# Kernel tuning notes

Measured on AMD Instinct MI355X. Metric: run time of the kernel, lower is better.

## Reference

```python
import math
import jax, jax.numpy as jnp
from jax import lax
import numpy as np

D_MODEL = 1024
BATCH = 4
SEQ = 8192
DEPTH = 1

N_HEADS = 16
HEAD_DIM = 64
N_KV_GROUPS = 4
HEADS_PER_GROUP = N_HEADS // N_KV_GROUPS
CMP_BLOCK = 32
CMP_STRIDE = 16
CMP_HIDDEN = 256
SEL_BLOCK = 64
N_SELECT = 16
WINDOW = 512
NSA_Q_BLOCK = 64
FORCE = 1e4
CONV_DIM = D_MODEL
CONV_WIDTH = 3
N_MEM = 256
MEM_HEADS = 4
MEM_HEAD_DIM = D_MODEL // MEM_HEADS
REL_BUCKETS = 32
REL_MAX_DIST = 128
D_FF = 2816
EPS = 1e-6
NEG = -1e30

NSA_WIDTH = N_HEADS * HEAD_DIM
KV_WIDTH = N_KV_GROUPS * HEAD_DIM
MEM_WIDTH = MEM_HEADS * MEM_HEAD_DIM
IN_SPLITS = (NSA_WIDTH, 6 * KV_WIDTH, 3 * N_HEADS, 3 * CONV_DIM, MEM_WIDTH, 3 * D_MODEL)
IN_WIDTH = NSA_WIDTH + 6 * KV_WIDTH + 3 * N_HEADS + 3 * CONV_DIM + MEM_WIDTH + 3 * D_MODEL


def rmsnorm(x, g):
    xf = x.astype(jnp.float32)
    y = xf * lax.rsqrt(jnp.mean(xf * xf, axis=-1, keepdims=True) + EPS)
    return (y * g.astype(jnp.float32)).astype(x.dtype)


def swiglu_ffn(h, w_in, w_out):
    a, b = jnp.split(h @ w_in, 2, axis=-1)
    return (jax.nn.silu(a) * b) @ w_out


def masked_softmax(s, valid):
    return jax.nn.softmax(jnp.where(valid, s.astype(jnp.float32), NEG), axis=-1)


def rel_bucket(dist):
    n = jnp.maximum(dist, 0)
    max_exact = REL_BUCKETS // 2
    nf = jnp.maximum(n, 1).astype(jnp.float32)
    large = max_exact + (jnp.log(nf / max_exact) / math.log(REL_MAX_DIST / max_exact)
                         * (REL_BUCKETS - max_exact)).astype(jnp.int32)
    large = jnp.minimum(large, REL_BUCKETS - 1)
    return jnp.where(n < max_exact, n, large)


def compress(kv, pe, w1, w2):
    b, s, g, d = kv.shape
    ratio = CMP_BLOCK // CMP_STRIDE
    n_chunks = s // CMP_STRIDE
    chunks = kv.reshape(b, n_chunks, CMP_STRIDE, g, d)
    blocks = jnp.concatenate([chunks[:, r:n_chunks - ratio + 1 + r] for r in range(ratio)], axis=2)
    blocks = blocks + pe[None, None, :, None, :]
    n_cmp = blocks.shape[1]
    flat = blocks.transpose(0, 1, 3, 2, 4).reshape(b, n_cmp, g, CMP_BLOCK * d)
    return jax.nn.silu(flat @ w1) @ w2


def cmp_to_sel_matrix(n_cmp, n_sel):
    cs = jnp.arange(n_cmp)[:, None] * CMP_STRIDE
    ss = jnp.arange(n_sel)[None, :] * SEL_BLOCK
    ov = jnp.maximum(jnp.minimum(cs + CMP_BLOCK, ss + SEL_BLOCK) - jnp.maximum(cs, ss), 0)
    return ov.astype(jnp.float32) / CMP_BLOCK


def nsa_attention(q, k_cmp, v_cmp, k_slc, v_slc, k_win, v_win, gates, rel_bias):
    b, s, h, d = q.shape
    g, r = N_KV_GROUPS, HEADS_PER_GROUP
    n_cmp = k_cmp.shape[1]
    n_sel = s // SEL_BLOCK
    top = min(N_SELECT, n_sel)
    scale = d ** -0.5
    qg = q.reshape(b, s, g, r, d)
    gg = gates.reshape(b, s, g, r, 3)
    bias_grk = rel_bias.reshape(REL_BUCKETS, g, r).transpose(1, 0, 2)
    sel_map = cmp_to_sel_matrix(n_cmp, n_sel)
    cmp_end = jnp.arange(n_cmp) * CMP_STRIDE + CMP_BLOCK - 1
    ks_blocks = k_slc.reshape(b, n_sel, SEL_BLOCK, g, d).transpose(0, 3, 1, 2, 4)
    vs_blocks = v_slc.reshape(b, n_sel, SEL_BLOCK, g, d).transpose(0, 3, 1, 2, 4)
    pad = ((0, 0), (WINDOW, 0), (0, 0), (0, 0))
    kw_pad = jnp.pad(k_win, pad)
    vw_pad = jnp.pad(v_win, pad)
    bi = jnp.arange(b)[:, None, None, None]
    gi = jnp.arange(g)[None, :, None, None]

    def dense_bias(dist):
        qn, kn = dist.shape
        return rel_bias[rel_bucket(dist)].reshape(qn, kn, g, r).transpose(2, 3, 0, 1)

    def block(i):
        s0 = i * NSA_Q_BLOCK
        t = s0 + jnp.arange(NSA_Q_BLOCK)
        qb = lax.dynamic_slice_in_dim(qg, s0, NSA_Q_BLOCK, axis=1)
        gb = lax.dynamic_slice_in_dim(gg, s0, NSA_Q_BLOCK, axis=1)
        valid_c = cmp_end[None, :] <= t[:, None]
        s_c = jnp.einsum('bqgrd,bcgd->bgrqc', qb, k_cmp) * scale + dense_bias(t[:, None] - cmp_end[None, :])
        p_c = masked_softmax(s_c, valid_c) * jnp.any(valid_c, axis=-1)[:, None].astype(jnp.float32)
        o_c = jnp.einsum('bgrqc,bcgd->bqgrd', p_c.astype(v_cmp.dtype), v_cmp)
        imp = jnp.einsum('bgrqc,cn->bgqn', p_c, sel_map)
        blk = jnp.arange(n_sel)[None, :]
        cur = (t // SEL_BLOCK)[:, None]
        valid_b = blk <= cur
        forced = (blk == 0) | (blk == cur) | (blk == cur - 1)
        score = jnp.where(valid_b, imp + jnp.where(forced, FORCE, 0.0), -FORCE)
        _, idx = lax.top_k(score, top)
        ks = ks_blocks[bi, gi, idx].reshape(b, g, NSA_Q_BLOCK, top * SEL_BLOCK, d)
        vs = vs_blocks[bi, gi, idx].reshape(b, g, NSA_Q_BLOCK, top * SEL_BLOCK, d)
        pos = (idx[..., None] * SEL_BLOCK + jnp.arange(SEL_BLOCK)).reshape(b, g, NSA_Q_BLOCK, top * SEL_BLOCK)
        dist_s = t[None, None, :, None] - pos
        bias_s = bias_grk[gi, rel_bucket(dist_s)].transpose(0, 1, 4, 2, 3)
        s_s = jnp.einsum('bqgrd,bgqtd->bgrqt', qb, ks) * scale + bias_s
        p_s = masked_softmax(s_s, (dist_s >= 0)[:, :, None])
        o_s = jnp.einsum('bgrqt,bgqtd->bqgrd', p_s.astype(vs.dtype), vs)
        kw = lax.dynamic_slice_in_dim(kw_pad, s0, NSA_Q_BLOCK + WINDOW, axis=1)
        vw = lax.dynamic_slice_in_dim(vw_pad, s0, NSA_Q_BLOCK + WINDOW, axis=1)
        kp = s0 - WINDOW + jnp.arange(NSA_Q_BLOCK + WINDOW)
        dist_w = t[:, None] - kp[None, :]
        valid_w = (kp[None, :] >= 0) & (dist_w >= 0) & (dist_w < WINDOW)
        s_w = jnp.einsum('bqgrd,bkgd->bgrqk', qb, kw) * scale + dense_bias(dist_w)
        p_w = masked_softmax(s_w, valid_w)
        o_w = jnp.einsum('bgrqk,bkgd->bqgrd', p_w.astype(vw.dtype), vw)
        return gb[..., 0:1] * o_c + gb[..., 1:2] * o_s + gb[..., 2:3] * o_w

    out = lax.map(block, jnp.arange(s // NSA_Q_BLOCK))
    return out.transpose(1, 0, 2, 3, 4, 5).reshape(b, s, h * d)


def short_gated_conv(conv_in, conv_w, conv_b):
    gate_b, gate_c, x_in = jnp.split(conv_in, 3, axis=-1)
    u = gate_c * x_in
    y = lax.conv_general_dilated(u, conv_w[:, None, :], window_strides=(1,),
                                 padding=((CONV_WIDTH - 1, 0),),
                                 dimension_numbers=('NWC', 'WIO', 'NWC'),
                                 feature_group_count=u.shape[-1])
    return gate_b * (y + conv_b)


def memory_attention(q_mem, mem, mem_norm_g, w_mem_kv, q_g, k_g):
    b, s, _ = q_mem.shape
    m = mem.shape[1]
    km, vm = jnp.split(rmsnorm(mem, mem_norm_g) @ w_mem_kv, 2, axis=-1)
    km = rmsnorm(km.reshape(b, m, MEM_HEADS, MEM_HEAD_DIM), k_g)
    vm = vm.reshape(b, m, MEM_HEADS, MEM_HEAD_DIM)
    qm = rmsnorm(q_mem.reshape(b, s, MEM_HEADS, MEM_HEAD_DIM), q_g)
    sm = jnp.einsum('bshd,bmhd->bhsm', qm, km) * MEM_HEAD_DIM ** -0.5
    pm = jax.nn.softmax(sm.astype(jnp.float32), axis=-1).astype(vm.dtype)
    return jnp.einsum('bhsm,bmhd->bshd', pm, vm).reshape(b, s, MEM_WIDTH)


def hybrid_layer(x, mem, ffn1_norm_g, ffn1_w_in, ffn1_w_out, mix_norm_g, w_in, q_norm_g, k_norm_g,
                 cmp_pe_k, cmp_w1_k, cmp_w2_k, cmp_pe_v, cmp_w1_v, cmp_w2_v, conv_w, conv_b,
                 mem_norm_g, w_mem_kv, mem_q_norm_g, mem_k_norm_g, w_out,
                 ffn2_norm_g, ffn2_w_in, ffn2_w_out, rel_bias):
    b, s, _ = x.shape
    x = x + 0.5 * swiglu_ffn(rmsnorm(x, ffn1_norm_g), ffn1_w_in, ffn1_w_out)
    h = rmsnorm(x, mix_norm_g)
    split_points = np.cumsum(IN_SPLITS)[:-1].tolist()
    q, kv, nsa_g, conv_in, q_mem, merge_g = jnp.split(h @ w_in, split_points, axis=-1)
    q = rmsnorm(q.reshape(b, s, N_HEADS, HEAD_DIM), q_norm_g)
    kc, vc, ks, vs, kw, vw = [t.reshape(b, s, N_KV_GROUPS, HEAD_DIM) for t in jnp.split(kv, 6, axis=-1)]
    k_cmp = rmsnorm(compress(kc, cmp_pe_k, cmp_w1_k, cmp_w2_k), k_norm_g)
    v_cmp = compress(vc, cmp_pe_v, cmp_w1_v, cmp_w2_v)
    gates = jax.nn.sigmoid(nsa_g.astype(jnp.float32)).astype(x.dtype).reshape(b, s, N_HEADS, 3)
    o_nsa = nsa_attention(q, k_cmp, v_cmp, rmsnorm(ks, k_norm_g), vs, rmsnorm(kw, k_norm_g), vw,
                          gates, rel_bias)
    o_conv = short_gated_conv(conv_in, conv_w, conv_b)
    o_mem = memory_attention(q_mem, mem, mem_norm_g, w_mem_kv, mem_q_norm_g, mem_k_norm_g)
    g_nsa, g_conv, g_mem = jnp.split(jax.nn.sigmoid(merge_g.astype(jnp.float32)).astype(x.dtype), 3, axis=-1)
    x = x + (g_nsa * o_nsa + g_conv * o_conv + g_mem * o_mem) @ w_out
    x = x + 0.5 * swiglu_ffn(rmsnorm(x, ffn2_norm_g), ffn2_w_in, ffn2_w_out)
    return x


def setup_inputs(seed: int = 0) -> dict:
    key = jax.random.key(seed)
    keys = iter(jax.random.split(key, 32))
    L = DEPTH

    def nrm(shape, scale):
        return jax.random.normal(next(keys), shape, jnp.float32) * scale

    def w(shape, fan_in):
        return nrm(shape, fan_in ** -0.5)

    def gain(shape):
        return 1.0 + nrm(shape, 0.05)

    return {
        "x": nrm((BATCH, SEQ, D_MODEL), 1.0),
        "mem": nrm((BATCH, N_MEM, D_MODEL), 1.0),
        "ffn1_norm_g": gain((L, D_MODEL)),
        "ffn1_w_in": w((L, D_MODEL, 2 * D_FF), D_MODEL),
        "ffn1_w_out": w((L, D_FF, D_MODEL), D_FF),
        "mix_norm_g": gain((L, D_MODEL)),
        "w_in": w((L, D_MODEL, IN_WIDTH), D_MODEL),
        "q_norm_g": gain((L, HEAD_DIM)),
        "k_norm_g": gain((L, HEAD_DIM)),
        "cmp_pe_k": nrm((L, CMP_BLOCK, HEAD_DIM), 0.1),
        "cmp_w1_k": w((L, CMP_BLOCK * HEAD_DIM, CMP_HIDDEN), CMP_BLOCK * HEAD_DIM),
        "cmp_w2_k": w((L, CMP_HIDDEN, HEAD_DIM), CMP_HIDDEN),
        "cmp_pe_v": nrm((L, CMP_BLOCK, HEAD_DIM), 0.1),
        "cmp_w1_v": w((L, CMP_BLOCK * HEAD_DIM, CMP_HIDDEN), CMP_BLOCK * HEAD_DIM),
        "cmp_w2_v": w((L, CMP_HIDDEN, HEAD_DIM), CMP_HIDDEN),
        "conv_w": w((L, CONV_WIDTH, CONV_DIM), CONV_WIDTH),
        "conv_b": nrm((L, CONV_DIM), 0.02),
        "mem_norm_g": gain((L, D_MODEL)),
        "w_mem_kv": w((L, D_MODEL, 2 * MEM_WIDTH), D_MODEL),
        "mem_q_norm_g": gain((L, MEM_HEAD_DIM)),
        "mem_k_norm_g": gain((L, MEM_HEAD_DIM)),
        "w_out": w((L, D_MODEL, D_MODEL), D_MODEL),
        "ffn2_norm_g": gain((L, D_MODEL)),
        "ffn2_w_in": w((L, D_MODEL, 2 * D_FF), D_MODEL),
        "ffn2_w_out": w((L, D_FF, D_MODEL), D_FF),
        "rel_bias": nrm((REL_BUCKETS, N_HEADS), 0.5),
    }

# ... rest of the reference not shown
```

## Files before the change

### kernel.hip

```cpp
#include <hip/hip_runtime.h>
#include <cstdio>
#include <cstdint>

__device__ __forceinline__ int lane_fresh() { int l; asm volatile("v_mbcnt_lo_u32_b32 %0, -1, 0\n\tv_mbcnt_hi_u32_b32 %0, -1, %0" : "=v"(l)); return l; }
namespace pg8 {
#define PG8_LAS __attribute__((address_space(3)))
typedef unsigned short bf16_t;
typedef short bf16x8 __attribute__((ext_vector_type(8)));
typedef float f32x4 __attribute__((ext_vector_type(4)));
typedef unsigned u32x4 __attribute__((ext_vector_type(4)));
typedef unsigned u32x2 __attribute__((ext_vector_type(2)));
constexpr int BM = 256, BK = 64, HALF = 128, HTB = HALF * BK * 2, STAGE_BYTES = 8 * HTB, NXCD = 8, WGM = 8;

__host__ __device__ __forceinline__ int lds_byte(int r, int c) { const int st = (r >> 4) * 2 + (c >> 5), rr = r & 15, cc = c & 31, ob = rr * 64 + cc * 2; return st * 1024 + (ob ^ (((ob >> 9) & 1) << 5)); }
__host__ __device__ __forceinline__ void stage_rc(int b, int& R, int& C) { const int st = b / 1024, sb = b % 1024, swz = sb ^ (((sb >> 9) & 1) << 5); R = (st >> 1) * 16 + swz / 64; C = (st & 1) * 32 + (swz % 64) / 2; }
__host__ __device__ __forceinline__ int perm32(int rho) { const int n = rho >> 4, i = rho & 15; return 8 * (i >> 2) + 4 * n + (i & 3); }

struct Unit { int pm, pn; };
struct Gemm { const bf16_t* A; const bf16_t* Bt; int M, N, K, lda; };

struct StaticOrder {
    int nM, nN, nwg, G, c;
    __host__ __device__ void init(int M, int N, int G_, int c_) { nM = M / BM; nN = N / BM; nwg = nM * nN; G = G_; c = c_; }
    __host__ __device__ bool next(int i, Unit& u) const {
// ... 197 lines not shown
__device__ __forceinline__ float bf2f(unsigned short v) { return __uint_as_float((unsigned)v << 16); }
__device__ __forceinline__ unsigned f2bf(float f) { unsigned u = __float_as_uint(f); return (u + 0x7fffu + ((u >> 16) & 1u)) >> 16; }
typedef __bf16 bf16x2v_t __attribute__((ext_vector_type(2))); typedef float f32x2v_t __attribute__((ext_vector_type(2)));
__device__ __forceinline__ unsigned pk2(float lo, float hi) { return __builtin_bit_cast(unsigned, __builtin_convertvector((f32x2v_t){lo, hi}, bf16x2v_t)); }
template <int CTRL> __device__ __forceinline__ float dppf(float x) { return __builtin_bit_cast(float, __builtin_amdgcn_mov_dpp(__builtin_bit_cast(int, x), CTRL, 0xf, 0xf, true)); }
__device__ __forceinline__ float xor16f(float x) { return __builtin_bit_cast(float, __builtin_amdgcn_ds_swizzle(__builtin_bit_cast(int, x), 0x401F)); }
__device__ __forceinline__ float half_lo(float x, float& hi_) { auto rr = __builtin_amdgcn_permlane32_swap(__float_as_uint(x), __float_as_uint(x), false, false); hi_ = __uint_as_float(rr[1]); return __uint_as_float(rr[0]); }
__device__ __forceinline__ float wave_sum(float v) {
    v += dppf<0xB1>(v); v += dppf<0x4E>(v); v += dppf<0x141>(v); v += dppf<0x140>(v); v += xor16f(v);
    float h; const float l = half_lo(v, h); return l + h;
}
__device__ __forceinline__ float wave_max(float v) {
    v = fmaxf(v, dppf<0xB1>(v)); v = fmaxf(v, dppf<0x4E>(v)); v = fmaxf(v, dppf<0x141>(v)); v = fmaxf(v, dppf<0x140>(v)); v = fmaxf(v, xor16f(v));
    float h; const float l = half_lo(v, h); return fmaxf(l, h);
}
__device__ __forceinline__ float fast_exp2(float x) { return __builtin_amdgcn_exp2f(x); }
__device__ __forceinline__ float fast_rcp(float x) { return __builtin_amdgcn_rcpf(x); }
__device__ __forceinline__ float sigmoidf_(float v) { return fast_rcp(1.f + fast_exp2(-v * LOG2E)); }
__device__ __forceinline__ float siluf_(float v) { return v * sigmoidf_(v); }
__device__ __forceinline__ void unpack8(const u32x4 w, float* f) {
    f[0] = __uint_as_float(w.x << 16); f[1] = __uint_as_float(w.x & 0xffff0000u);
    f[2] = __uint_as_float(w.y << 16); f[3] = __uint_as_float(w.y & 0xffff0000u);
    f[4] = __uint_as_float(w.z << 16); f[5] = __uint_as_float(w.z & 0xffff0000u);
    f[6] = __uint_as_float(w.w << 16); f[7] = __uint_as_float(w.w & 0xffff0000u);
}

struct Args {
    const float* in[26];
    float* out;
    unsigned char* ws;
};
enum { I_X = 0, I_MEM, I_F1G, I_F1WI, I_F1WO, I_MIXG, I_WIN, I_QG, I_KG, I_PEK, I_W1K, I_W2K, I_PEV, I_W1V, I_W2V, I_CONVW, I_CONVB,
       I_MEMG, I_WMKV, I_MQG, I_MKG, I_WOUT, I_F2G, I_F2WI, I_F2WO, I_RELB };

__device__ __forceinline__ int src_swiglu(int n) { return ((n & 128) ? FF : 0) + 128 * (n >> 8) + (n & 127); }
__device__ __forceinline__ int src_win(int n) {
    const int pn = n >> 8, c = n & 255;
    if (pn < TKV0) return C_Q + 64 * (4 * pn + ((c >> 5) & 3)) + 32 * (c >> 7) + (c & 31);
    if (pn < TNG) return C_KV + 256 * (pn - TKV0) + 64 * ((c >> 5) & 3) + 32 * (c >> 7) + (c & 31);
    if (pn == TNG) return c < 48 ? C_NG + c : -1;
    if (pn < TGB0) return ((c & 128) ? C_XI : C_GC) + 128 * (pn - TCU0) + (c & 127);
    if (pn < TQM0) return C_GB + 256 * (pn - TGB0) + c;
    if (pn < TMG0) return C_QM + 256 * (pn - TQM0) + c;
    return C_MG + 256 * (pn - TMG0) + c;
}

template <int MAP>
__device__ __forceinline__ void transpose_item64(const float* W, int K, int N, const float* gk, bf16* WT, LAS float* scr, int item, int lane) {
    const int kblocks = K / 64, nb = item / kblocks, kb = item % kblocks, k0 = 64 * kb, n0 = 64 * nb;
    const int nq = (lane & 15) * 4, kr = lane >> 4, n = n0 + nq;
    const int src = (MAP == 0) ? n : (MAP == 1) ? src_swiglu(n) : src_win(n);
    f32x4 v[16];
#pragma unroll
    for (int i = 0; i < 16; ++i) { const int kk = 4 * i + kr; v[i] = (src >= 0) ? *(const f32x4*)(W + (size_t)(k0 + kk) * N + src) : (f32x4){0.f, 0.f, 0.f, 0.f}; }
#pragma unroll
    for (int i = 0; i < 16; ++i) { const int kk = 4 * i + kr; const float g = gk ? gk[k0 + kk] : 1.f;
        LAS float* d = scr + kk * 65 + nq; d[0] = v[i][0] * g; d[1] = v[i][1] * g; d[2] = v[i][2] * g; d[3] = v[i][3] * g; }
    asm volatile("s_waitcnt lgkmcnt(0)" ::: "memory");
    const int c = lane & 7;
#pragma unroll
    for (int j = 0; j < 8; ++j) { const int nn = (lane >> 3) + 8 * j; const LAS float* sp = scr + (8 * c) * 65 + nn;
        u32x4 o; o.x = pk2(sp[0 * 65], sp[1 * 65]); o.y = pk2(sp[2 * 65], sp[3 * 65]); o.z = pk2(sp[4 * 65], sp[5 * 65]); o.w = pk2(sp[6 * 65], sp[7 * 65]);
        *(u32x4*)(WT + (size_t)(n0 + nn) * K + k0 + 8 * c) = o; }
    asm volatile("s_waitcnt lgkmcnt(0)" ::: "memory");
}


struct EpiSwiglu {
    static constexpr bool PERM = true;
    bf16* act; const float* ssq;
    __device__ __forceinline__ void operator()(const f32x4 (&acc)[2][2][4][2], const pg8::Unit& u, int wr, int wc, int fr, int fq) const {
        float rsv[8];
#pragma unroll
        for (int i = 0; i < 8; ++i) rsv[i] = ssq[u.pm * 256 + (i >> 2) * 128 + wr * 64 + (i & 3) * 16 + fr];
#pragma unroll
        for (int ai = 0; ai < 2; ++ai)
#pragma unroll
            for (int m = 0; m < 4; ++m) {
                const int row = u.pm * 256 + ai * 128 + wr * 64 + m * 16 + fr;
                const float rs = rsqrtf(rsv[ai * 4 + m] * (1.f / DM) + EPS);
                float o[8];
#pragma unroll
                for (int n = 0; n < 2; ++n)
#pragma unroll
                    for (int e = 0; e < 4; ++e) { const float a = acc[ai][0][m][n][e] * rs, b = acc[ai][1][m][n][e] * rs; o[4 * n + e] = siluf_(a) * b; }
                u32x4 w; w.x = pk2(o[0], o[1]); w.y = pk2(o[2], o[3]); w.z = pk2(o[4], o[5]); w.w = pk2(o[6], o[7]);
                *(u32x4*)(act + (size_t)row * FF + u.pn * 128 + wc * 32 + fq * 8) = w;
            }
    }
};

template <bool LAST> struct EpiResidB {
    static constexpr bool PERM = true;
    bf16* xb; float alpha; float* ssq; float* out;
    __device__ __forceinline__ void operator()(const f32x4 (&acc)[2][2][4][2], const pg8::Unit& u, int wr, int wc, int fr, int fq) const {
        u32x4 bs[16];
#pragma unroll
        for (int i = 0; i < 16; ++i) { const int row = u.pm * 256 + (i >> 3) * 128 + wr * 64 + ((i >> 1) & 3) * 16 + fr;
            bs[i] = *(const u32x4*)(xb + (size_t)row * DM + u.pn * 256 + (i & 1) * 128 + wc * 32 + fq * 8); }
#pragma unroll
        for (int ai = 0; ai < 2; ++ai)
#pragma unroll
            for (int m = 0; m < 4; ++m) {
                const int row = u.pm * 256 + ai * 128 + wr * 64 + m * 16 + fr;
                float ss = 0.f;
#pragma unroll
                for (int bj = 0; bj < 2; ++bj) {
// ... 461 lines not shown
        const LAS float* rlb = (const LAS float*)(lds + NL_RLUT) + r * RLS + 191 + 4 * hi;
        const LAS unsigned* swp = (const LAS unsigned*)(lds + NL_SELM + tok * 16);
#define NEAR_SETUP(b_) const int jj_ = (nf + (b_)) < cur ? (nf + (b_)) : cur; const bool cs_ = ((b_) < nn) && ((swp[jj_ >> 5] >> (jj_ & 31)) & 1u); \
        const LAS float* rb_ = rlb - (t - 64 * jj_); const float cv_ = cs_ ? -mref : -1e30f
        { NEAR_SETUP(0); NB_HEAD(pA0, pA1, cv_, 0, false, 0, FIX1); }
        { NEAR_SETUP(1); NB_STEPK(pB0, pB1, cv_, pA0, pA1, 0, false, 0, FIX1, true, 1); }
        { NEAR_SETUP(2); NB_STEPK(pA0, pA1, cv_, pB0, pB1, 1, false, 0, FIX1, true, 2); }
        NB_TAIL(pA0, pA1, 2);
#undef NEAR_SETUP
    }
            break;
        }
        if (st < nstepsA) {
            const int sbufw = (st & 1) * NL_SBUF;
#pragma unroll
            for (int b = 0; b < NBS; ++b) NSA_STAGE((st + 1) * NBS + b, sbufw ^ NL_SBUF, b);
            const LAS unsigned char* tb = lds + sbufw; const int sw = st - nstepsG; const int db0 = t - 64 * (w0 + 3 * sw);
            if (sw < 2) {
                { const int lo_ = db0 - (WIN - 1) - 4 * hi;       NB_HEAD(pA0, pA1, cfar, 0, false, 0, FIXM); }
                { const int lo_ = db0 - 64 - (WIN - 1) - 4 * hi;  NB_STEPK(pB0, pB1, cfar, pA0, pA1, 0, false, 0, FIXM, true, 1); }
                { const int lo_ = db0 - 128 - (WIN - 1) - 4 * hi; NB_STEPK(pA0, pA1, cfar, pB0, pB1, 1, false, 0, FIXM, true, 2); }
                NB_TAIL(pA0, pA1, 2);
            } else {
                const LAS float* rlb = (const LAS float*)(lds + NL_RLUT) + r * RLS + 191 + 4 * hi; const float cv_ = -mref;
                { const LAS float* rb_ = rlb - db0;         NB_HEAD(pA0, pA1, cv_, 0, false, 0, FIX1); }
                { const LAS float* rb_ = rlb - (db0 - 64);  NB_STEPK(pB0, pB1, cv_, pA0, pA1, 0, false, 0, FIX1, true, 1); }
                { const LAS float* rb_ = rlb - (db0 - 128); NB_STEPK(pA0, pA1, cv_, pB0, pB1, 1, false, 0, FIX1, true, 2); }
                NB_TAIL(pA0, pA1, 2);
                NSA_WINDOW_END();
            }
            asm volatile("s_waitcnt vmcnt(0) lgkmcnt(0)" ::: "memory");
            __syncthreads();
            continue;
        }
        const int sbuf = (st & 1) * NL_SBUF;
        const int j0 = (st - nstepsA) * NBS;
        const LAS unsigned* swp = (const LAS unsigned*)(lds + NL_SELM + tok * 16);
        const int wi = j0 >> 5; const unsigned wa_ = swp[wi], wb_ = swp[wi < 3 ? wi + 1 : 3];
        {
          const int jn = j0 + NBS; const bool nextnear = jn >= nfp;
#pragma unroll
          for (int b = 0; b < NBS; ++b) { int jj = nextnear ? nf + b : jn + b; const int jmax = nextnear ? cur : nf - 1; jj = jj < jmax ? jj : jmax;
              glds16s(ksseg + (size_t)jj * 4096, (unsigned)ksrc, (unsigned)__builtin_amdgcn_readfirstlane((int)(lds0 + (unsigned)((sbuf ^ NL_SBUF) + b * 16384) + wdst)));
              glds16s(vsseg + (size_t)jj * 4096, (unsigned)vsrc, (unsigned)__builtin_amdgcn_readfirstlane((int)(lds0 + (unsigned)((sbuf ^ NL_SBUF) + b * 16384 + 8192) + wdst))); } }
        const int bend = (nf - j0) < NBS ? (nf - j0) : NBS;
        {
            const unsigned sel3 = (unsigned)((((unsigned long long)wb_ << 32) | wa_) >> (j0 & 31));
            const bool cs0 = sel3 & 1u, cs1 = (1 < bend) && (sel3 & 2u), cs2 = (2 < bend) && (sel3 & 4u);
            const bool n0 = __ballot(cs0) != 0ull, n1 = __ballot(cs1) != 0ull, n2 = __ballot(cs2) != 0ull;
            const int cnt = (n0 ? 1 : 0) + (n1 ? 1 : 0) + (n2 ? 1 : 0);
            const int ka = n0 ? 0 : n1 ? 1 : 2, kb2 = (n0 && n1) ? 1 : 2;
            const bool csa = ka == 0 ? cs0 : ka == 1 ? cs1 : cs2, csb = kb2 == 1 ? cs1 : cs2, csc = cs2;
            const LAS unsigned char* tb = lds + sbuf;
            if (wave >= 4) __builtin_amdgcn_s_barrier();
            if (cnt == 1) { NB_HEAD(pA0, pA1, (csa ? cfar : -1e30f), ka, false, 0, FIX0); NB_TAIL(pA0, pA1, ka); }
            else if (cnt == 2) { NB_HEAD(pA0, pA1, (csa ? cfar : -1e30f), ka, true, kb2, FIX0); NB_STEP(pB0, pB1, (csb ? cfar : -1e30f), pA0, pA1, ka, false, 0, FIX0); NB_TAIL(pB0, pB1, kb2); }
            else if (cnt == 3) { NB_HEAD(pA0, pA1, (csa ? cfar : -1e30f), 0, true, 1, FIX0); NB_STEP(pB0, pB1, (csb ? cfar : -1e30f), pA0, pA1, 0, true, 2, FIX0); NB_STEP(pA0, pA1, (csc ? cfar : -1e30f), pB0, pB1, 1, false, 0, FIX0); NB_TAIL(pA0, pA1, 2); }
            if (wave < 4) __builtin_amdgcn_s_barrier();
        }
        asm volatile("s_waitcnt vmcnt(0) lgkmcnt(0)" ::: "memory");
        __syncthreads();
    }
#undef NB_KX
#undef NB_KLD2
#undef NB_KRD
#undef NB_VRD
#undef NB_VFR
#undef NB_PAF
#undef NB_GAPA
#undef NB_GAPB
#undef NB_GAPBP
#undef NB_CIN
#undef NB_HEAD
#undef NB_STEP
#undef NB_STEPK
#undef NB_TAIL
#undef NB_TGAP
    }
#undef NSA_STAGE
#undef NSA_GATE
#undef NSA_WINDOW_END
#undef NSA_PARK
    { const int lane2 = lane_fresh(), wave2 = wave, c2 = lane2 & 31, hi2 = lane2 >> 5, r2 = c2 & 3;
      const size_t tl2 = (size_t)bl * SEQ + qb * 64 + 8 * wave2 + (c2 >> 2);
      const float gt1b = P.gates[tl2 * 48 + (g * 4 + r2) * 3 + 1];
      const float l = half_sum(lsum); const float sc = gt1b * (l > 0.f ? fast_rcp(l) : 0.f);
      const LAS unsigned* park = (const LAS unsigned*)(lds + NL_IMP) + wave2 * 1056 + lane2;
      bf16* orow = P.onsa + tl2 * DM + (g * 4 + r2) * 64; const int hi = hi2;
#pragma unroll
      for (int q4 = 0; q4 < 4; ++q4) {
          const unsigned a0 = park[64 * (2 * q4)], a1 = park[64 * (2 * q4 + 1)], b0 = park[64 * (8 + 2 * q4)], b1 = park[64 * (8 + 2 * q4 + 1)];
          u32x2 w0_; w0_.x = cvtpk(__uint_as_float(a0 << 16) + sc * o0[4 * q4], __uint_as_float(a0 & 0xffff0000u) + sc * o0[4 * q4 + 1]);
                     w0_.y = cvtpk(__uint_as_float(a1 << 16) + sc * o0[4 * q4 + 2], __uint_as_float(a1 & 0xffff0000u) + sc * o0[4 * q4 + 3]);
          u32x2 w1_; w1_.x = cvtpk(__uint_as_float(b0 << 16) + sc * o1[4 * q4], __uint_as_float(b0 & 0xffff0000u) + sc * o1[4 * q4 + 1]);
                     w1_.y = cvtpk(__uint_as_float(b1 << 16) + sc * o1[4 * q4 + 2], __uint_as_float(b1 & 0xffff0000u) + sc * o1[4 * q4 + 3]);
          *(u32x2*)(orow + 8 * q4 + 4 * hi) = w0_; *(u32x2*)(orow + 32 + 8 * q4 + 4 * hi) = w1_;
      } }
    asm volatile("s_waitcnt lgkmcnt(0)" ::: "memory");
    __syncthreads();
}
#undef NSA_READS
#undef NSA_VREADS01
#undef NSA_SOFTMAX_NEAR
#undef NSA_SOFTMAX_FARMASK
#undef NSA_QK
#undef NSA_PV
#undef NSA_SOFTMAX_GENERAL

constexpr int ML_A = 0, ML_ABUF = 32768, ML_B = 65536, ML_BBUF = 32768;
__device__ __forceinline__ void mem_unit_lds(const bf16* qm, const bf16* kmn, const bf16* vmt, bf16* omem, LAS unsigned char* lds, int tl0, int bglob, int hm, float mref, const int wave, const bool first, const bf16* kb_next, bf16x8_t (&qf)[16], const bf16* qm_next) {
    const int lane = lane_fresh(), tid = wave * 64 + lane, c = lane & 31, hi = lane >> 5;
// ... 169 lines not shown
        if ((++sp & 255u) == 0u) { if (xb_ld(&bar[XB_TMO])) break; if (sp > XB_SPIN_CAP) { atomicAdd(&bar[XB_TMO], 1u); break; } }
    }
    nloc = mine > 0u ? mine : 1u; nx = cnt > 0u ? cnt : 1u;
}

__device__ __forceinline__ void xcd_barrier(const XcdBarrier& b) {
    asm volatile("s_waitcnt vmcnt(0)" ::: "memory");
    __syncthreads();
    if (b.wv == 0 && lane_fresh() == 0) {
        unsigned* bar = b.bar; unsigned bx_ = b.x;
        asm volatile("" : "+s"(bar), "+s"(bx_));
        __builtin_amdgcn_s_waitcnt(0);
        unsigned nloc = b.st[0], nx = b.st[1];
        if (nloc == 0u) { xcd_barrier_complete(bar, bx_, nloc, nx); b.st[0] = nloc; b.st[1] = nx; }
        const unsigned old = xb_add(&bar[XB_XSUB(bx_)], 1u);
        const unsigned gen = old / nloc;
        if (old + 1u == (gen + 1u) * nloc) {
            __builtin_amdgcn_fence(__ATOMIC_RELEASE, "agent");
            asm volatile("s_waitcnt vmcnt(0)" ::: "memory");
            const unsigned og = xb_add(&bar[XB_TOP], 1u);
            const unsigned tg = og / nx;
            if (og + 1u == (tg + 1u) * nx) xb_add(&bar[XB_TOPGEN], 1u);
            else XB_SPIN(xb_ld(&bar[XB_TOPGEN]) == tg, bar);
            __builtin_amdgcn_fence(__ATOMIC_ACQUIRE, "agent");
            xb_add(&bar[XB_XGEN(bx_)], 1u);
            asm volatile("s_waitcnt vmcnt(0)" ::: "memory");
        } else {
            XB_SPIN(xb_ld(&bar[XB_XGEN(bx_)]) == gen, bar);
            __builtin_amdgcn_fence(__ATOMIC_ACQUIRE, "agent");
            asm volatile("s_waitcnt vmcnt(0)" ::: "memory");
        }
    }
    __syncthreads();
}


__global__ void __launch_bounds__(512, 2) fwd_megakernel(Args args) {
    extern __shared__ __attribute__((aligned(16))) unsigned char lds_raw[];
    LAS unsigned char* lds = (LAS unsigned char*)lds_raw;
    const int wave = __builtin_amdgcn_readfirstlane((int)threadIdx.x >> 6);
    const int G = gridDim.x, bx = blockIdx.x;
    const int gw = bx * 8 + wave, NGW = G * 8;
    unsigned char* ws = args.ws;
    { volatile LAS unsigned* st = (volatile LAS unsigned*)(lds + LDS_BYTES - 64); const int t_ = wave * 64 + lane_fresh(); if (t_ < 8) st[t_] = 0u; }
    __syncthreads();
    const XcdBarrier bar = xcd_barrier_post((unsigned*)(ws + WS_CTL), (volatile LAS unsigned*)(lds + LDS_BYTES - 64), wave);
    const float* x = args.in[I_X]; float* out = args.out;

    {
        const int lane = lane_fresh();
        LAS float* scr = (LAS float*)(lds + wave * 16640);
        constexpr int I1 = (DM / 64) * (FF2 / 64), I2 = (FF / 64) * (DM / 64), I3 = (DM / 64) * (INWP / 64), I4 = (DM / 64) * (DM / 64);
        constexpr int I7 = (2048 / 64) * (256 / 64), I9 = (DM / 64) * (2048 / 64);
        constexpr int NITEMS = 2 * I1 + 2 * I2 + I3 + I4 + 2 * I7 + I9 + 8;
        for (int it = gw; it < NITEMS; it += NGW) {
            int r = it;
            if (r < I1) { transpose_item64<1>(args.in[I_F1WI], DM, FF2, args.in[I_F1G], W1T, scr, r, lane); continue; } r -= I1;
            if (r < I3) { transpose_item64<2>(args.in[I_WIN], DM, INW, args.in[I_MIXG], WINT, scr, r, lane); continue; } r -= I3;
            if (r < I1) { transpose_item64<1>(args.in[I_F2WI], DM, FF2, args.in[I_F2G], W3T, scr, r, lane); continue; } r -= I1;
            if (r < I2) { transpose_item64<0>(args.in[I_F1WO], FF, DM, nullptr, W2T, scr, r, lane); continue; } r -= I2;
            if (r < I2) { transpose_item64<0>(args.in[I_F2WO], FF, DM, nullptr, W4T, scr, r, lane); continue; } r -= I2;
            if (r < I4) { transpose_item64<0>(args.in[I_WOUT], DM, DM, nullptr, WOT, scr, r, lane); continue; } r -= I4;
            if (r < I7) { transpose_item64<0>(args.in[I_W1K], 2048, 256, nullptr, WC1T, scr, r, lane); continue; } r -= I7;
            if (r < I7) { transpose_item64<0>(args.in[I_W1V], 2048, 256, nullptr, WC1T + (size_t)256 * 2048, scr, r, lane); continue; } r -= I7;
            if (r < I9) { transpose_item64<0>(args.in[I_WMKV], DM, 2048, args.in[I_MEMG], WMKVT, scr, r, lane); continue; } r -= I9;
            if (r < 4) { transpose_item64<0>(args.in[I_W2K], 256, 64, nullptr, WC2T, scr, r, lane); continue; } r -= 4;
            transpose_item64<0>(args.in[I_W2V], 256, 64, nullptr, WC2T + 64 * 256, scr, r, lane);
        }
        for (int row = gw; row < T; row += 2 * NGW) {
            const int row2 = row + NGW;
            const bool has2 = row2 < T; const int rb = has2 ? row2 : row;
            const f32x4* xa = (const f32x4*)(x + (size_t)row * DM) + lane; const f32x4* xc = (const f32x4*)(x + (size_t)rb * DM) + lane;
            f32x4 va[4], vb[4];
#pragma unroll
            for (int j = 0; j < 4; ++j) { va[j] = xa[64 * j]; vb[j] = xc[64 * j]; }
            float sa = 0.f, sb = 0.f;
            u32x2* oa = (u32x2*)(XB + (size_t)row * DM) + lane; u32x2* ob = (u32x2*)(XB + (size_t)rb * DM) + lane;
#pragma unroll
            for (int j = 0; j < 4; ++j) {
                sa += va[j][0] * va[j][0] + va[j][1] * va[j][1] + va[j][2] * va[j][2] + va[j][3] * va[j][3];
                sb += vb[j][0] * vb[j][0] + vb[j][1] * vb[j][1] + vb[j][2] * vb[j][2] + vb[j][3] * vb[j][3];
                u32x2 w; w.x = pk2(va[j][0], va[j][1]); w.y = pk2(va[j][2], va[j][3]); oa[64 * j] = w;
                if (has2) { u32x2 w2; w2.x = pk2(vb[j][0], vb[j][1]); w2.y = pk2(vb[j][2], vb[j][3]); ob[64 * j] = w2; } }
            sa = wave_sum(sa); sb = wave_sum(sb);
            if (lane == 0) { ssq0[row] = sa; ssq1[row] = 0.f; ssq2[row] = 0.f; if (has2) { ssq0[row2] = sb; ssq1[row2] = 0.f; ssq2[row2] = 0.f; } }
        }
        for (int row = gw; row < NB * NMEM; row += NGW) {
            const f32x4* xr = (const f32x4*)(args.in[I_MEM] + (size_t)row * DM) + lane; f32x4 v[4]; float ss = 0.f;
#pragma unroll
            for (int j = 0; j < 4; ++j) { v[j] = xr[64 * j]; ss += v[j][0] * v[j][0] + v[j][1] * v[j][1] + v[j][2] * v[j][2] + v[j][3] * v[j][3]; }
            const float rs = rsqrtf(wave_sum(ss) * (1.f / DM) + EPS);
            u32x2* o8 = (u32x2*)(MEMN + (size_t)row * DM) + lane;
#pragma unroll
            for (int j = 0; j < 4; ++j) { u32x2 w; w.x = pk2(v[j][0] * rs, v[j][1] * rs); w.y = pk2(v[j][2] * rs, v[j][3] * rs); o8[64 * j] = w; }
        }
        for (int o = gw; o < 512; o += NGW) {
            const int kvsel = o >> 8, n = o & 255; const float* pe = args.in[kvsel ? I_PEV : I_PEK]; const float* w1 = args.in[kvsel ? I_W1V : I_W1K];
            float s = 0.f;
            for (int k = lane; k < 2048; k += 64) s += pe[k] * w1[(size_t)k * 256 + n];
            s = wave_sum(s); if (lane == 0) bias1[o] = s;
        }
    }
    xcd_barrier(bar);

    {
        pg8::Gemm g{XB, W1T, T, FF2, DM, DM}; pg8::StaticOrder S; S.init(T, FF2, G, bx);
        EpiSwiglu E{ACT, ssq0};
        pg8::gemm_phase<EpiSwiglu, pg8::StaticOrder, true, true>(lds, g, S, E, wave);
    }
    {
        pg8::Gemm g{MEMN, WMKVT, NB * NMEM, 2048, DM, DM}; pg8::StaticOrder S; S.init(NB * NMEM, 2048, G, bx);
        EpiMemKV E{KM, VM};
        pg8::gemm_phase<EpiMemKV, pg8::StaticOrder, true, true>(lds, g, S, E, wave);
    }
    xcd_barrier(bar);

    {
        const int lane_ = lane_fresh();
        for (int row = gw; row < NB * MH * NMEM; row += NGW) {
            bf16* kr = KM + (size_t)row * MHD + lane_ * 4; const u32x2 w = *(const u32x2*)kr;
            float k[4]; k[0] = __uint_as_float(w.x << 16); k[1] = __uint_as_float(w.x & 0xffff0000u); k[2] = __uint_as_float(w.y << 16); k[3] = __uint_as_float(w.y & 0xffff0000u);
            const float rs = rsqrtf(wave_sum(k[0] * k[0] + k[1] * k[1] + k[2] * k[2] + k[3] * k[3]) * (1.f / MHD) + EPS);
            const f32x4 gk = *(const f32x4*)(args.in[I_MKG] + lane_ * 4), gq = *(const f32x4*)(args.in[I_MQG] + lane_ * 4);
            u32x2 o; o.x = pk2(k[0] * rs * gk[0] * gq[0], k[1] * rs * gk[1] * gq[1]); o.y = pk2(k[2] * rs * gk[2] * gq[2], k[3] * rs * gk[3] * gq[3]);
            *(u32x2*)kr = o;
        }
        pg8::Gemm g{ACT, W2T, T, DM, FF, FF}; pg8::StaticOrder S; S.init(T, DM, G, bx);
        EpiResidB<false> E{XB, 0.5f, ssq1, nullptr};
        pg8::gemm_phase<EpiResidB<false>, pg8::StaticOrder, true, true>(lds, g, S, E, wave);
    }
    xcd_barrier(bar);

    for (int ch = 0; ch < NCHUNK; ++ch) {
        const int tok0 = ch * TC;
        {
            pg8::Gemm g{XB + (size_t)tok0 * DM, WINT, TC, INWP, DM, DM}; pg8::StaticOrder S; S.init(TC, INWP, G, bx);
            EpiMix E{ssq1 + tok0, args.in[I_QG], args.in[I_KG], QN, KV, GATES, UB, GB, QM, MG};
            pg8::gemm_phase<EpiMix, pg8::StaticOrder, true, true>(lds, g, S, E, wave);
        }
        xcd_barrier(bar);
        {
            constexpr int NU = 2 * BPC * NG * NCMPP / 256;
            pg8::Gemm g{KV, WC1T, NU * 256, 512, 2048, 1024}; pg8::PairOrder S{NU, NU / 2, G, bx};
            EpiHid E{HID, bias1};
            pg8::gemm_phase<EpiHid, pg8::PairOrder, false, true>(lds, g, S, E, wave);
            asm volatile("s_waitcnt vmcnt(0)" ::: "memory");
            __syncthreads();
            const int lane_ = lane_fresh();
            if (bx < NU) {
                const int kvsel = bx / (NU / 2); const int c = lane_ & 31, hi = lane_ >> 5; const int row = bx * 256 + wave * 32 + c;
                const bf16* hrow = HID + (size_t)row * 256 + 8 * hi; const bf16* wrow = WC2T + (size_t)kvsel * 64 * 256 + (size_t)c * 256 + 8 * hi;
                f32x16 a0, a1;
#pragma unroll
                for (int i = 0; i < 16; ++i) { a0[i] = 0.f; a1[i] = 0.f; }
                bf16x8_t hbv[16], w0v[16], w1v[16];
#pragma unroll
                for (int s2 = 0; s2 < 16; ++s2) { hbv[s2] = *(const bf16x8_t*)(hrow + 16 * s2); w0v[s2] = *(const bf16x8_t*)(wrow + 16 * s2); w1v[s2] = *(const bf16x8_t*)(wrow + 32 * 256 + 16 * s2); }
                __builtin_amdgcn_sched_barrier(0);
#pragma unroll
                for (int s2 = 0; s2 < 16; ++s2) {
                    a0 = __builtin_amdgcn_mfma_f32_32x32x16_bf16(w0v[s2], hbv[s2], a0, 0, 0, 0);
                    a1 = __builtin_amdgcn_mfma_f32_32x32x16_bf16(w1v[s2], hbv[s2], a1, 0, 0, 0);
                }
                if (kvsel == 0) {
                    float ss = 0.f;
#pragma unroll
                    for (int i = 0; i < 16; ++i) ss += a0[i] * a0[i] + a1[i] * a1[i];
                    const float rs = rsqrtf(half_sum(ss) * (1.f / 64.f) + EPS);
#pragma unroll
                    for (int i = 0; i < 16; ++i) { a0[i] *= rs * args.in[I_KG][crow(i, hi)]; a1[i] *= rs * args.in[I_KG][32 + crow(i, hi)]; }
                }
                const float keep = ((row & (NCMPP - 1)) == NCMP) ? 0.f : 1.f;
                bf16* orow = KCMP + (size_t)row * 64 + 4 * hi;
#pragma unroll
                for (int q4 = 0; q4 < 4; ++q4) {
                    u32x2 w0; w0.x = cvtpk(a0[4 * q4] * keep, a0[4 * q4 + 1] * keep); w0.y = cvtpk(a0[4 * q4 + 2] * keep, a0[4 * q4 + 3] * keep);
                    u32x2 w1; w1.x = cvtpk(a1[4 * q4] * keep, a1[4 * q4 + 1] * keep); w1.y = cvtpk(a1[4 * q4 + 2] * keep, a1[4 * q4 + 3] * keep);
                    *(u32x2*)(orow + 8 * q4) = w0; *(u32x2*)(orow + 32 + 8 * q4) = w1;
                }
            } else {
                float gmax = 0.f;
                { const f32x4 gk = *(const f32x4*)(args.in[I_MKG] + lane_ * 4), gq = *(const f32x4*)(args.in[I_MQG] + lane_ * 4);
                  gmax = wave_max(fmaxf(fmaxf(fabsf(gk[0] * gq[0]), fabsf(gk[1] * gq[1])), fmaxf(fabsf(gk[2] * gq[2]), fabsf(gk[3] * gq[3])))); }
                const float mrefm = 16.f * gmax * LOG2E * 1.02f;
                bf16x8_t qfm[16];
                for (int u = bx - NU; u < BPC * MH * (SEQ / 256); u += G - NU) { const int bl = u >> 7, hm = (u >> 5) & 3, tb = u & 31;
                    const int un = u + (G - NU); const bf16* kbn = (un < BPC * MH * (SEQ / 256)) ? KM + (size_t)((ch * BPC + (un >> 7)) * MH + ((un >> 5) & 3)) * NMEM * MHD : nullptr;
                    const bf16* qmn = (kbn != nullptr) ? QM + (size_t)((un >> 7) * SEQ + (un & 31) * 256) * DM + ((un >> 5) & 3) * MHD : nullptr;
                    mem_unit_lds(QM, KM, VM, OMEM, lds, bl * SEQ + tb * 256, ch * BPC + bl, hm, mrefm, wave, u == bx - NU, kbn, qfm, qmn); }
            }
        }
        xcd_barrier(bar);
        {
            NsaU U; U.qn = QN; U.kv = KV; U.kcmp = KCMP; U.gates = GATES; U.onsa = QN; U.relb = args.in[I_RELB]; U.kbound = 0.f;
            const int v = (G % 8 == 0) ? (bx % 8) * (G / 8) + bx / 8 : bx;
            for (int uu = v; uu < BPC * NG * 32; uu += G) {
                const int bg = uu >> 5, s5 = uu & 31;
                { LAS float* lut = (LAS float*)(lds + NL_LUT); const int g = bg & 3;
                  const int tid = wave * 64 + lane_fresh();
                  __syncthreads();
                  for (int i = tid; i < 4 * 129; i += 512) { const int rr = i / 129, n = i - rr * 129; lut[rr * LUTS + 1 + n] = args.in[I_RELB][rel_bucket(n) * NH + g * 4 + rr] * LOG2E; }
                  if (tid < 4) { float bm = -1e30f; for (int b_ = 0; b_ < 32; ++b_) bm = fmaxf(bm, args.in[I_RELB][b_ * NH + g * 4 + tid] * LOG2E); lut[tid * LUTS + 130] = bm; lut[tid * LUTS] = -1e30f;  }
                  if (tid < 64) { const float kmax_ = wave_max(fabsf(args.in[I_KG][tid])); if (tid == 0) lut[131] = 8.f * kmax_ * 1.01f; }
                  LAS float* rl = (LAS float*)(lds + NL_RLUT);
                  for (int i = tid; i < 4 * 256; i += 512) { const int rr = i >> 8, xx = i & 255, dist = 191 - xx;
                      rl[rr * RLS + xx] = dist < 0 ? -1e30f : args.in[I_RELB][rel_bucket(dist > 128 ? 128 : dist) * NH + g * 4 + rr] * LOG2E; }
                  __syncthreads(); }
#pragma unroll 1
                for (int k = 0; k < 4; ++k) { const int qb = (k == 0) ? s5 : (k == 1) ? 63 - s5 : (k == 2) ? 64 + s5 : 127 - s5;
                    nsa_unit(U, lds, bg >> 2, bg & 3, qb, wave); }
            }
        }
        xcd_barrier(bar);
        {
            const float* cw = args.in[I_CONVW]; const float* cb = args.in[I_CONVB];
            const int tid_ = wave * 64 + lane_fresh();
            for (size_t idx = (size_t)bx * 512 + tid_; idx < (size_t)TC * 128; idx += (size_t)G * 512) {
                const int tl = (int)(idx >> 7), c0 = (int)(idx & 127) * 8, s = tl & (SEQ - 1);
                float u0[8], u1[8], u2[8], gbv[8], gn[8], gc[8], gm[8], on[8], om[8];
                unpack8(*(const u32x4*)(UB + (size_t)tl * DM + c0), u2);
                if (s >= 1) unpack8(*(const u32x4*)(UB + (size_t)(tl - 1) * DM + c0), u1); else { for (int e = 0; e < 8; ++e) u1[e] = 0.f; }
                if (s >= 2) unpack8(*(const u32x4*)(UB + (size_t)(tl - 2) * DM + c0), u0); else { for (int e = 0; e < 8; ++e) u0[e] = 0.f; }
                unpack8(*(const u32x4*)(GB + (size_t)tl * DM + c0), gbv);
                { const u32x2 a8 = *(const u32x2*)(MG + (size_t)tl * 3072 + c0), b8 = *(const u32x2*)(MG + (size_t)tl * 3072 + 1024 + c0), c8 = *(const u32x2*)(MG + (size_t)tl * 3072 + 2048 + c0);
#pragma unroll
                  for (int e = 0; e < 4; ++e) { const float k255 = 1.f / 255.f;
                      gn[e] = (float)((a8.x >> (8 * e)) & 255u) * k255; gn[4 + e] = (float)((a8.y >> (8 * e)) & 255u) * k255;
                      gc[e] = (float)((b8.x >> (8 * e)) & 255u) * k255; gc[4 + e] = (float)((b8.y >> (8 * e)) & 255u) * k255;
                      gm[e] = (float)((c8.x >> (8 * e)) & 255u) * k255; gm[4 + e] = (float)((c8.y >> (8 * e)) & 255u) * k255; } }
                unpack8(*(const u32x4*)(QN + (size_t)tl * DM + c0), on);
                unpack8(*(const u32x4*)(OMEM + (size_t)tl * DM + c0), om);
                float o[8];
#pragma unroll
                for (int e = 0; e < 8; ++e) { const int c = c0 + e;
                    const float y = cw[c] * u0[e] + cw[DM + c] * u1[e] + cw[2 * DM + c] * u2[e] + cb[c];
                    o[e] = gn[e] * on[e] + gc[e] * (gbv[e] * y) + gm[e] * om[e]; }
                u32x4 w; w.x = pk2(o[0], o[1]); w.y = pk2(o[2], o[3]); w.z = pk2(o[4], o[5]); w.w = pk2(o[6], o[7]);
                *(u32x4*)(MERGED + (size_t)(tok0 + tl) * DM + c0) = w;
            }
        }
        xcd_barrier(bar);
    }

    {
        pg8::Gemm g{MERGED, WOT, T, DM, DM, DM}; pg8::StaticOrder S; S.init(T, DM, G, bx);
        EpiResidB<false> E{XB, 1.0f, ssq2, nullptr};
        pg8::gemm_phase<EpiResidB<false>, pg8::StaticOrder, true, true>(lds, g, S, E, wave);
    }
    xcd_barrier(bar);
    {
        pg8::Gemm g{XB, W3T, T, FF2, DM, DM}; pg8::StaticOrder S; S.init(T, FF2, G, bx);
        EpiSwiglu E{ACT, ssq2};
        pg8::gemm_phase<EpiSwiglu, pg8::StaticOrder, true, true>(lds, g, S, E, wave);
    }
    xcd_barrier(bar);
    {
        pg8::Gemm g{ACT, W4T, T, DM, FF, FF}; pg8::StaticOrder S; S.init(T, DM, G, bx);
        EpiResidB<true> E{XB, 0.5f, nullptr, out};
        pg8::gemm_phase<EpiResidB<true>, pg8::StaticOrder, true, true>(lds, g, S, E, wave);
    }
}

extern "C" void kernel_launch(void* const* d_in, const int* in_sizes, int n_in, void* d_out, int out_size, void* d_ws, size_t ws_size, hipStream_t stream) {
    static int grid = 0;
    if (grid == 0) {
        if (n_in != 26 || in_sizes[0] != T * DM || out_size != T * DM || ws_size < WS_END) {
            fprintf(stderr, "kernel_launch: unexpected shapes (n_in %d, in0 %d, out %d, ws %zu < %zu); nothing launched\n", n_in, n_in > 0 ? in_sizes[0] : -1, out_size, ws_size, (size_t)WS_END);
            grid = -1; return; }
        int dev = 0, cus = 0, per_cu = 0;
        (void)hipGetDevice(&dev); (void)hipDeviceGetAttribute(&cus, hipDeviceAttributeMultiprocessorCount, dev);
        (void)hipFuncSetAttribute((const void*)fwd_megakernel, hipFuncAttributeMaxDynamicSharedMemorySize, LDS_BYTES);
        (void)hipOccupancyMaxActiveBlocksPerMultiprocessor(&per_cu, (const void*)fwd_megakernel, 512, LDS_BYTES);
        if (per_cu < 1) { fprintf(stderr, "kernel_launch: occupancy query says %d blocks per CU\n", per_cu); per_cu = 1; }
        (void)hipGetLastError();
        grid = cus;
        if (grid != 256) fprintf(stderr, "kernel_launch: note: %d CUs\n", grid);
    }
    if (grid < 0) return;
    Args a{};
    for (int i = 0; i < 26; ++i) a.in[i] = (const float*)d_in[i];
    a.out = (float*)d_out; a.ws = (unsigned char*)d_ws;
    if (hipMemsetAsync((char*)d_ws + WS_CTL, 0, 16384, stream) != hipSuccess) { fprintf(stderr, "kernel_launch: hipMemsetAsync failed\n"); return; }
    hipLaunchKernelGGL(fwd_megakernel, dim3(grid), dim3(512), LDS_BYTES, stream, a);
    const hipError_t e = hipPeekAtLastError();
    if (e != hipSuccess) fprintf(stderr, "kernel_launch: launch failed: %s (grid %d)\n", hipGetErrorString(e), grid);
}
```

Measured before the change: 2.919 ms.

## Overlap weight transposes with GEMM tail, batch merge loads, drop NSA barriers

```diff
diff --git a/kernel.hip b/kernel.hip
--- a/kernel.hip
+++ b/kernel.hip
@@ -273,7 +273,7 @@
     const int src = (MAP == 0) ? n : (MAP == 1) ? src_swiglu(n) : src_win(n);
     f32x4 v[16];
 #pragma unroll
-    for (int i = 0; i < 16; ++i) { const int kk = 4 * i + kr; v[i] = (src >= 0) ? *(const f32x4*)(W + (size_t)(k0 + kk) * N + src) : (f32x4){0.f, 0.f, 0.f, 0.f}; }
+    for (int i = 0; i < 16; ++i) { const int kk = 4 * i + kr; v[i] = (src >= 0) ? __builtin_nontemporal_load((const f32x4*)(W + (size_t)(k0 + kk) * N + src)) : (f32x4){0.f, 0.f, 0.f, 0.f}; }
 #pragma unroll
     for (int i = 0; i < 16; ++i) { const int kk = 4 * i + kr; const float g = gk ? gk[k0 + kk] : 1.f;
         LAS float* d = scr + kk * 65 + nq; d[0] = v[i][0] * g; d[1] = v[i][1] * g; d[2] = v[i][2] * g; d[3] = v[i][3] * g; }
@@ -841,11 +841,9 @@
             const int ka = n0 ? 0 : n1 ? 1 : 2, kb2 = (n0 && n1) ? 1 : 2;
             const bool csa = ka == 0 ? cs0 : ka == 1 ? cs1 : cs2, csb = kb2 == 1 ? cs1 : cs2, csc = cs2;
             const LAS unsigned char* tb = lds + sbuf;
-            if (wave >= 4) __builtin_amdgcn_s_barrier();
             if (cnt == 1) { NB_HEAD(pA0, pA1, (csa ? cfar : -1e30f), ka, false, 0, FIX0); NB_TAIL(pA0, pA1, ka); }
             else if (cnt == 2) { NB_HEAD(pA0, pA1, (csa ? cfar : -1e30f), ka, true, kb2, FIX0); NB_STEP(pB0, pB1, (csb ? cfar : -1e30f), pA0, pA1, ka, false, 0, FIX0); NB_TAIL(pB0, pB1, kb2); }
             else if (cnt == 3) { NB_HEAD(pA0, pA1, (csa ? cfar : -1e30f), 0, true, 1, FIX0); NB_STEP(pB0, pB1, (csb ? cfar : -1e30f), pA0, pA1, 0, true, 2, FIX0); NB_STEP(pA0, pA1, (csc ? cfar : -1e30f), pB0, pB1, 1, false, 0, FIX0); NB_TAIL(pA0, pA1, 2); }
-            if (wave < 4) __builtin_amdgcn_s_barrier();
         }
         asm volatile("s_waitcnt vmcnt(0) lgkmcnt(0)" ::: "memory");
         __syncthreads();
@@ -1121,15 +1119,10 @@
         LAS float* scr = (LAS float*)(lds + wave * 16640);
         constexpr int I1 = (DM / 64) * (FF2 / 64), I2 = (FF / 64) * (DM / 64), I3 = (DM / 64) * (INWP / 64), I4 = (DM / 64) * (DM / 64);
         constexpr int I7 = (2048 / 64) * (256 / 64), I9 = (DM / 64) * (2048 / 64);
-        constexpr int NITEMS = 2 * I1 + 2 * I2 + I3 + I4 + 2 * I7 + I9 + 8;
+        constexpr int NITEMS = I1 + 2 * I7 + I9 + 8;
         for (int it = gw; it < NITEMS; it += NGW) {
             int r = it;
             if (r < I1) { transpose_item64<1>(args.in[I_F1WI], DM, FF2, args.in[I_F1G], W1T, scr, r, lane); continue; } r -= I1;
-            if (r < I3) { transpose_item64<2>(args.in[I_WIN], DM, INW, args.in[I_MIXG], WINT, scr, r, lane); continue; } r -= I3;
-            if (r < I1) { transpose_item64<1>(args.in[I_F2WI], DM, FF2, args.in[I_F2G], W3T, scr, r, lane); continue; } r -= I1;
-            if (r < I2) { transpose_item64<0>(args.in[I_F1WO], FF, DM, nullptr, W2T, scr, r, lane); continue; } r -= I2;
-            if (r < I2) { transpose_item64<0>(args.in[I_F2WO], FF, DM, nullptr, W4T, scr, r, lane); continue; } r -= I2;
-            if (r < I4) { transpose_item64<0>(args.in[I_WOUT], DM, DM, nullptr, WOT, scr, r, lane); continue; } r -= I4;
             if (r < I7) { transpose_item64<0>(args.in[I_W1K], 2048, 256, nullptr, WC1T, scr, r, lane); continue; } r -= I7;
             if (r < I7) { transpose_item64<0>(args.in[I_W1V], 2048, 256, nullptr, WC1T + (size_t)256 * 2048, scr, r, lane); continue; } r -= I7;
             if (r < I9) { transpose_item64<0>(args.in[I_WMKV], DM, 2048, args.in[I_MEMG], WMKVT, scr, r, lane); continue; } r -= I9;
@@ -1142,7 +1135,7 @@
             const f32x4* xa = (const f32x4*)(x + (size_t)row * DM) + lane; const f32x4* xc = (const f32x4*)(x + (size_t)rb * DM) + lane;
             f32x4 va[4], vb[4];
 #pragma unroll
-            for (int j = 0; j < 4; ++j) { va[j] = xa[64 * j]; vb[j] = xc[64 * j]; }
+            for (int j = 0; j < 4; ++j) { va[j] = __builtin_nontemporal_load(xa + 64 * j); vb[j] = __builtin_nontemporal_load(xc + 64 * j); }
             float sa = 0.f, sb = 0.f;
             u32x2* oa = (u32x2*)(XB + (size_t)row * DM) + lane; u32x2* ob = (u32x2*)(XB + (size_t)rb * DM) + lane;
 #pragma unroll
@@ -1181,6 +1174,13 @@
         pg8::Gemm g{MEMN, WMKVT, NB * NMEM, 2048, DM, DM}; pg8::StaticOrder S; S.init(NB * NMEM, 2048, G, bx);
         EpiMemKV E{KM, VM};
         pg8::gemm_phase<EpiMemKV, pg8::StaticOrder, true, true>(lds, g, S, E, wave);
+        { constexpr int K2 = (FF / 64) * (DM / 64), K3 = (DM / 64) * (INWP / 64), NK = K2 + K3; const int nkv = (NB * NMEM / 256) * (2048 / 256);
+          const bool idle = (G > nkv) ? (bx >= nkv) : true; const int nl = (G > nkv) ? G - nkv : G, il = (G > nkv) ? bx - nkv : bx;
+          if (idle) { const int lane = lane_fresh(); LAS float* scr = (LAS float*)(lds + wave * 16640);
+            asm volatile("s_waitcnt vmcnt(0) lgkmcnt(0)" ::: "memory"); __syncthreads();
+            for (int it = il * 8 + wave; it < NK; it += nl * 8) { int r = it;
+                if (r < K2) { transpose_item64<0>(args.in[I_F1WO], FF, DM, nullptr, W2T, scr, r, lane); continue; } r -= K2;
+                transpose_item64<2>(args.in[I_WIN], DM, INW, args.in[I_MIXG], WINT, scr, r, lane); } } }
     }
     xcd_barrier(bar);
 
@@ -1206,6 +1206,14 @@
             pg8::Gemm g{XB + (size_t)tok0 * DM, WINT, TC, INWP, DM, DM}; pg8::StaticOrder S; S.init(TC, INWP, G, bx);
             EpiMix E{ssq1 + tok0, args.in[I_QG], args.in[I_KG], QN, KV, GATES, UB, GB, QM, MG};
             pg8::gemm_phase<EpiMix, pg8::StaticOrder, true, true>(lds, g, S, E, wave);
+            { constexpr int J1 = (DM / 64) * (FF2 / 64), J2 = (FF / 64) * (DM / 64), J4 = (DM / 64) * (DM / 64), NJ = J1 + J2 + J4;
+              const int nwg3 = (TC / 256) * (INWP / 256), rem = nwg3 % G; const bool light = (rem == 0) || (bx >= rem);
+              if (light) { const int lane = lane_fresh(); LAS float* scr = (LAS float*)(lds + wave * 16640); const int nl = (rem == 0) ? G : G - rem, il = (rem == 0) ? bx : bx - rem;
+                asm volatile("s_waitcnt vmcnt(0) lgkmcnt(0)" ::: "memory"); __syncthreads();
+                for (int it = il * 8 + wave; it < NJ; it += nl * 8) { int r = it;
+                    if (r < J1) { transpose_item64<1>(args.in[I_F2WI], DM, FF2, args.in[I_F2G], W3T, scr, r, lane); continue; } r -= J1;
+                    if (r < J2) { transpose_item64<0>(args.in[I_F2WO], FF, DM, nullptr, W4T, scr, r, lane); continue; } r -= J2;
+                    transpose_item64<0>(args.in[I_WOUT], DM, DM, nullptr, WOT, scr, r, lane); } } }
         }
         xcd_barrier(bar);
         {
@@ -1284,28 +1292,37 @@
         {
             const float* cw = args.in[I_CONVW]; const float* cb = args.in[I_CONVB];
             const int tid_ = wave * 64 + lane_fresh();
-            for (size_t idx = (size_t)bx * 512 + tid_; idx < (size_t)TC * 128; idx += (size_t)G * 512) {
-                const int tl = (int)(idx >> 7), c0 = (int)(idx & 127) * 8, s = tl & (SEQ - 1);
+            struct Raw { u32x4 u2, u1, u0, gb, on, om; u32x2 a8, b8, c8; };
+            auto ldraw = [&](const int tl, const int c0, Raw& r) {
+                const int s = tl & (SEQ - 1); const u32x4 z4 = {0u, 0u, 0u, 0u};
+                r.u2 = *(const u32x4*)(UB + (size_t)tl * DM + c0);
+                r.u1 = (s >= 1) ? *(const u32x4*)(UB + (size_t)(tl - 1) * DM + c0) : z4;
+                r.u0 = (s >= 2) ? *(const u32x4*)(UB + (size_t)(tl - 2) * DM + c0) : z4;
+                r.gb = __builtin_nontemporal_load((const u32x4*)(GB + (size_t)tl * DM + c0));
+                r.a8 = __builtin_nontemporal_load((const u32x2*)(MG + (size_t)tl * 3072 + c0)); r.b8 = __builtin_nontemporal_load((const u32x2*)(MG + (size_t)tl * 3072 + 1024 + c0)); r.c8 = __builtin_nontemporal_load((const u32x2*)(MG + (size_t)tl * 3072 + 2048 + c0));
+                r.on = __builtin_nontemporal_load((const u32x4*)(QN + (size_t)tl * DM + c0));
+                r.om = __builtin_nontemporal_load((const u32x4*)(OMEM + (size_t)tl * DM + c0)); };
+            auto finish = [&](const int tl, const int c0, const Raw& r) {
                 float u0[8], u1[8], u2[8], gbv[8], gn[8], gc[8], gm[8], on[8], om[8];
-                unpack8(*(const u32x4*)(UB + (size_t)tl * DM + c0), u2);
-                if (s >= 1) unpack8(*(const u32x4*)(UB + (size_t)(tl - 1) * DM + c0), u1); else { for (int e = 0; e < 8; ++e) u1[e] = 0.f; }
-                if (s >= 2) unpack8(*(const u32x4*)(UB + (size_t)(tl - 2) * DM + c0), u0); else { for (int e = 0; e < 8; ++e) u0[e] = 0.f; }
-                unpack8(*(const u32x4*)(GB + (size_t)tl * DM + c0), gbv);
-                { const u32x2 a8 = *(const u32x2*)(MG + (size_t)tl * 3072 + c0), b8 = *(const u32x2*)(MG + (size_t)tl * 3072 + 1024 + c0), c8 = *(const u32x2*)(MG + (size_t)tl * 3072 + 2048 + c0);
-#pragma unroll
-                  for (int e = 0; e < 4; ++e) { const float k255 = 1.f / 255.f;
-                      gn[e] = (float)((a8.x >> (8 * e)) & 255u) * k255; gn[4 + e] = (float)((a8.y >> (8 * e)) & 255u) * k255;
-                      gc[e] = (float)((b8.x >> (8 * e)) & 255u) * k255; gc[4 + e] = (float)((b8.y >> (8 * e)) & 255u) * k255;
-                      gm[e] = (float)((c8.x >> (8 * e)) & 255u) * k255; gm[4 + e] = (float)((c8.y >> (8 * e)) & 255u) * k255; } }
-                unpack8(*(const u32x4*)(QN + (size_t)tl * DM + c0), on);
-                unpack8(*(const u32x4*)(OMEM + (size_t)tl * DM + c0), om);
+                unpack8(r.u2, u2); unpack8(r.u1, u1); unpack8(r.u0, u0); unpack8(r.gb, gbv); unpack8(r.on, on); unpack8(r.om, om);
+#pragma unroll
+                for (int e = 0; e < 4; ++e) { const float k255 = 1.f / 255.f;
+                    gn[e] = (float)((r.a8.x >> (8 * e)) & 255u) * k255; gn[4 + e] = (float)((r.a8.y >> (8 * e)) & 255u) * k255;
+                    gc[e] = (float)((r.b8.x >> (8 * e)) & 255u) * k255; gc[4 + e] = (float)((r.b8.y >> (8 * e)) & 255u) * k255;
+                    gm[e] = (float)((r.c8.x >> (8 * e)) & 255u) * k255; gm[4 + e] = (float)((r.c8.y >> (8 * e)) & 255u) * k255; }
                 float o[8];
 #pragma unroll
                 for (int e = 0; e < 8; ++e) { const int c = c0 + e;
                     const float y = cw[c] * u0[e] + cw[DM + c] * u1[e] + cw[2 * DM + c] * u2[e] + cb[c];
                     o[e] = gn[e] * on[e] + gc[e] * (gbv[e] * y) + gm[e] * om[e]; }
                 u32x4 w; w.x = pk2(o[0], o[1]); w.y = pk2(o[2], o[3]); w.z = pk2(o[4], o[5]); w.w = pk2(o[6], o[7]);
-                *(u32x4*)(MERGED + (size_t)(tok0 + tl) * DM + c0) = w;
+                *(u32x4*)(MERGED + (size_t)(tok0 + tl) * DM + c0) = w; };
+            for (size_t idx = (size_t)bx * 512 + tid_; idx < (size_t)TC * 128; idx += (size_t)G * 1024) {
+                const size_t idxb = idx + (size_t)G * 512; const bool hasb = idxb < (size_t)TC * 128;
+                const int tla = (int)(idx >> 7), c0 = (int)(idx & 127) * 8, tlb = hasb ? (int)(idxb >> 7) : tla;
+                Raw ra, rb; ldraw(tla, c0, ra); ldraw(tlb, c0, rb);
+                __builtin_amdgcn_sched_barrier(0);
+                finish(tla, c0, ra); if (hasb) finish(tlb, c0, rb);
             }
         }
         xcd_barrier(bar);
```

After: 2.788 ms. -4.5%, faster.
